# Kernel optimization log

Hardware: AMD Instinct MI355X
Metric: run time of the kernel (lower is better)

Reference implementation:

```python
"""One sandwich-normalised, adaLN-conditioned hybrid decoder layer.

Sub-layer 1 (token mixing, Griffin-style parallel gated merge):
  h = RMSNorm(x) * (1 + scale1(c)) + shift1(c)
  one combined input projection of h -> [gMLP u | gMLP v | MLA q-latent | MLA kv-latent | MLA rotary key | gate_A | gate_B]
  branch A: chunked causal gMLP spatial gating u * (W_s v + b) per 128-position chunk and per channel group
  branch B: multi-head latent attention (low-rank q / kv compression, decoupled shared rotary key), causal
  merged = sigmoid(gate_A) * proj_A(A) + sigmoid(gate_B) * proj_B(B); y = merged @ W_out
  x = x + gate1(c) * RMSNorm_post(y)
Sub-layer 2 (channel mixing): gated MLP with causal depthwise conv (width 3) between up-projection and activation,
  with the same sandwich-norm + adaLN modulation.
Inputs: x (BATCH, SEQ, D_MODEL) f32, c (BATCH, D_MODEL) f32, positions (BATCH, SEQ) int32, plus parameters.
Output: (BATCH, SEQ, D_MODEL).
"""
import jax, jax.numpy as jnp
from jax import lax
import numpy as np

D_MODEL = 2048
BATCH = 8
SEQ = 2048
DEPTH = 1

GM_WIDTH = 2048
CHUNK = 128
GM_GROUPS = 16
GM_GROUP_DIM = GM_WIDTH // GM_GROUPS
MLA_HEADS = 16
Q_LORA = 512
KV_LORA = 256
QK_NOPE = 128
QK_ROPE = 64
V_HEAD = 128
ROPE_THETA = 10000.0
Q_BLOCK = 128
D_FF = 5632
CONV_W = 3
EPS = 1e-6
N_MOD = 6
IN_SIZES = (GM_WIDTH, GM_WIDTH, Q_LORA, KV_LORA, QK_ROPE, D_MODEL, D_MODEL)
IN_COLS = sum(IN_SIZES)
IN_SPLITS = tuple(int(s) for s in np.cumsum(IN_SIZES)[:-1])


def rmsnorm(x, g):
    xf = x.astype(jnp.float32)
    y = xf * lax.rsqrt(jnp.mean(xf * xf, axis=-1, keepdims=True) + EPS)
    return (y * g.astype(jnp.float32)).astype(x.dtype)


def layernorm(x, g, b):
    xf = x.astype(jnp.float32)
    mu = jnp.mean(xf, axis=-1, keepdims=True)
    var = jnp.mean(jnp.square(xf - mu), axis=-1, keepdims=True)
    y = (xf - mu) * lax.rsqrt(var + EPS)
    return (y * g.astype(jnp.float32) + b.astype(jnp.float32)).astype(x.dtype)


def rope_tables(positions, dtype):
    inv = ROPE_THETA ** (-jnp.arange(0, QK_ROPE, 2, dtype=jnp.float32) / QK_ROPE)
    ang = positions.astype(jnp.float32)[..., None] * inv
    return jnp.cos(ang).astype(dtype), jnp.sin(ang).astype(dtype)


def apply_rope(x, cos, sin):
    x1, x2 = jnp.split(x, 2, axis=-1)
    return jnp.concatenate([x1 * cos - x2 * sin, x2 * cos + x1 * sin], axis=-1)


def gmlp_spatial_gating(u, v, ln_g, ln_b, w_s, b_s):
    B, S, _ = v.shape
    v = layernorm(v, ln_g, ln_b)
    v = v.reshape(B, S // CHUNK, CHUNK, GM_GROUPS, GM_GROUP_DIM)
    mask = jnp.tril(jnp.ones((CHUNK, CHUNK), dtype=w_s.dtype))
    mixed = jnp.einsum('bnpgd,gqp->bnqgd', v, w_s * mask) + b_s.T[None, None, :, :, None]
    return u * mixed.reshape(B, S, GM_WIDTH)


def mla_attention(q_lat, kv_lat, k_pe, positions, q_norm_g, w_uq, kv_norm_g, w_ukv):
    B, S, _ = q_lat.shape
    q = (rmsnorm(q_lat, q_norm_g) @ w_uq).reshape(B, S, MLA_HEADS, QK_NOPE + QK_ROPE)
    kv = (rmsnorm(kv_lat, kv_norm_g) @ w_ukv).reshape(B, S, MLA_HEADS, QK_NOPE + V_HEAD)
    q_nope, q_pe = q[..., :QK_NOPE], q[..., QK_NOPE:]
    k_nope, v = kv[..., :QK_NOPE], kv[..., QK_NOPE:]
    cos, sin = rope_tables(positions, q.dtype)
    q_pe = apply_rope(q_pe, cos[:, :, None], sin[:, :, None])
    k_pe = apply_rope(k_pe, cos, sin)
    q = jnp.concatenate([q_nope, q_pe], axis=-1)
    k = jnp.concatenate([k_nope, jnp.broadcast_to(k_pe[:, :, None], (B, S, MLA_HEADS, QK_ROPE))], axis=-1)
    scale = (QK_NOPE + QK_ROPE) ** -0.5
    n_blocks = S // Q_BLOCK
    q_blocks = q.reshape(B, n_blocks, Q_BLOCK, MLA_HEADS, QK_NOPE + QK_ROPE).transpose(1, 0, 2, 3, 4)
    key_pos = jnp.arange(S)

    def attend(args):
        qb, i = args
        s = jnp.einsum('bqhd,bkhd->bhqk', qb, k).astype(jnp.float32) * scale
        q_pos = i * Q_BLOCK + jnp.arange(Q_BLOCK)
        causal = key_pos[None, :] <= q_pos[:, None]
        s = jnp.where(causal[None, None], s, -1e30)
        p = jax.nn.softmax(s, axis=-1).astype(v.dtype)
        return jnp.einsum('bhqk,bkhd->bqhd', p, v)

    o = lax.map(attend, (q_blocks, jnp.arange(n_blocks)))
    return o.transpose(1, 0, 2, 3, 4).reshape(B, S, MLA_HEADS * V_HEAD)


def causal_dwconv(h, w, b):
    S = h.shape[1]
    hp = jnp.pad(h, ((0, 0), (CONV_W - 1, 0), (0, 0)))
    return sum(w[k] * hp[:, k:k + S] for k in range(CONV_W)) + b


def setup_inputs(seed: int = 0) -> dict:
    key = jax.random.key(seed)
    ks = jax.random.split(key, 32)
    f32 = jnp.float32
    nrm = lambda k, shape, s: jax.random.normal(k, shape, f32) * s
    gain = lambda k, n: 1.0 + 0.02 * jax.random.normal(k, (n,), f32)
    offset = jax.random.randint(ks[2], (BATCH, 1), 0, 4096, dtype=jnp.int32)
    positions = (jnp.arange(SEQ, dtype=jnp.int32)[None, :] + offset).astype(jnp.int32)
    return {
        "x": nrm(ks[0], (BATCH, SEQ, D_MODEL), 1.0),
        "c": nrm(ks[1], (BATCH, D_MODEL), 1.0),
        "positions": positions,
        "w_ada": nrm(ks[3], (D_MODEL, N_MOD * D_MODEL), 0.5 * D_MODEL ** -0.5),
        "b_ada": nrm(ks[4], (N_MOD * D_MODEL,), 0.01),
        "pre_norm1_g": gain(ks[5], D_MODEL),
        "w_in": nrm(ks[6], (D_MODEL, IN_COLS), D_MODEL ** -0.5),
        "gm_ln_g": gain(ks[7], GM_WIDTH),
        "gm_ln_b": nrm(ks[8], (GM_WIDTH,), 0.01),
        "gm_w_s": nrm(ks[9], (GM_GROUPS, CHUNK, CHUNK), CHUNK ** -0.5),
        "gm_b_s": 1.0 + 0.02 * jax.random.normal(ks[10], (GM_GROUPS, CHUNK), f32),
        "w_branch_a": nrm(ks[11], (GM_WIDTH, D_MODEL), GM_WIDTH ** -0.5),
        "q_norm_g": gain(ks[12], Q_LORA),
        "w_uq": nrm(ks[13], (Q_LORA, MLA_HEADS * (QK_NOPE + QK_ROPE)), Q_LORA ** -0.5),
        "kv_norm_g": gain(ks[14], KV_LORA),
        "w_ukv": nrm(ks[15], (KV_LORA, MLA_HEADS * (QK_NOPE + V_HEAD)), KV_LORA ** -0.5),
        "w_branch_b": nrm(ks[16], (MLA_HEADS * V_HEAD, D_MODEL), (MLA_HEADS * V_HEAD) ** -0.5),
        "w_out": nrm(ks[17], (D_MODEL, D_MODEL), D_MODEL ** -0.5),
        "post_norm1_g": gain(ks[18], D_MODEL),
        "pre_norm2_g": gain(ks[19], D_MODEL),
        "w_up": nrm(ks[20], (D_MODEL, 2 * D_FF), D_MODEL ** -0.5),
        "conv_w": nrm(ks[21], (CONV_W, 2 * D_FF), CONV_W ** -0.5),
        "conv_b": nrm(ks[22], (2 * D_FF,), 0.01),
        "w_down": nrm(ks[23], (D_FF, D_MODEL), D_FF ** -0.5),
        "post_norm2_g": gain(ks[24], D_MODEL),
    }


def reference(x, c, positions, w_ada, b_ada, pre_norm1_g, w_in, gm_ln_g, gm_ln_b, gm_w_s, gm_b_s,
              w_branch_a, q_norm_g, w_uq, kv_norm_g, w_ukv, w_branch_b, w_out, post_norm1_g,
              pre_norm2_g, w_up, conv_w, conv_b, w_down, post_norm2_g):
    B = x.shape[0]
    mod = (jax.nn.silu(c) @ w_ada + b_ada).reshape(B, N_MOD, D_MODEL)
    shift1, scale1, gate1 = mod[:, None, 0], mod[:, None, 1], mod[:, None, 2]
    shift2, scale2, gate2 = mod[:, None, 3], mod[:, None, 4], mod[:, None, 5]

    for _ in range(DEPTH):
        h = rmsnorm(x, pre_norm1_g) * (1.0 + scale1) + shift1
        z = h @ w_in
        u, v, q_lat, kv_lat, k_pe, g_a, g_b = jnp.split(z, IN_SPLITS, axis=-1)
        y_a = gmlp_spatial_gating(jax.nn.gelu(u), jax.nn.gelu(v), gm_ln_g, gm_ln_b, gm_w_s, gm_b_s) @ w_branch_a
        y_b = mla_attention(q_lat, kv_lat, k_pe, positions, q_norm_g, w_uq, kv_norm_g, w_ukv) @ w_branch_b
        merged = jax.nn.sigmoid(g_a) * y_a + jax.nn.sigmoid(g_b) * y_b
        x = x + gate1 * rmsnorm(merged @ w_out, post_norm1_g)

        h = rmsnorm(x, pre_norm2_g) * (1.0 + scale2) + shift2
        up = causal_dwconv(h @ w_up, conv_w, conv_b)
        gate_h, val_h = jnp.split(up, 2, axis=-1)
        ffn = (jax.nn.silu(gate_h) * val_h) @ w_down
        x = x + gate2 * rmsnorm(ffn, post_norm2_g)
    return x
```

## Files before the change

### kernel.hip

```cpp
#include <hip/hip_runtime.h>
#include <hip/hip_cooperative_groups.h>
#include <cstdio>
#include <cstdint>
#include <cmath>
namespace cg = cooperative_groups;
#ifndef MK_LAUNCHES
#define MK_LAUNCHES 1
#endif
namespace pg8 {
#define PG8_LAS __attribute__((address_space(3)))
typedef unsigned short bf16_t;
typedef short bf16x8 __attribute__((ext_vector_type(8)));
typedef float f32x4 __attribute__((ext_vector_type(4)));
typedef unsigned u32x4 __attribute__((ext_vector_type(4)));
constexpr int BM = 256, BK = 64, HALF = 128, HTB = HALF * BK * 2  , STAGE_BYTES = 8 * HTB, NXCD = 8, WGM = 8;

__host__ __device__ __forceinline__ int lds_byte(int r, int c) { const int st = (r >> 4) * 2 + (c >> 5), rr = r & 15, cc = c & 31, ob = rr * 64 + cc * 2; return st * 1024 + (ob ^ (((ob >> 9) & 1) << 5)); }
__host__ __device__ __forceinline__ void stage_rc(int b, int& R, int& C) { const int st = b / 1024, sb = b % 1024, swz = sb ^ (((sb >> 9) & 1) << 5); R = (st >> 1) * 16 + swz / 64; C = (st & 1) * 32 + (swz % 64) / 2; }
__host__ __device__ __forceinline__ int perm32(int rho) { const int n = rho >> 4, i = rho & 15; return 8 * (i >> 2) + 4 * n + (i & 3); }

struct Unit { int pm, pn; };
struct Gemm { const bf16_t* A; const bf16_t* Bt; int M, N, K, lda, kpairA; };

struct StaticOrder {
    int nM, nN, nwg, G, c;
    __host__ __device__ void init(int M, int N, int G_, int c_) { nM = M / BM; nN = N / BM; nwg = nM * nN; G = G_; c = c_; }
    __host__ __device__ bool next(int i, Unit& u) const {
        const long L = (long)i * G + c; if (L >= nwg) return false;
        int wgid = (int)L; { const int q = nwg / NXCD, r = nwg % NXCD, xcd = wgid % NXCD, off = wgid / NXCD; wgid = (xcd < r ? xcd * (q + 1) : r * (q + 1) + (xcd - r) * q) + off; }
        const int nig = WGM * nN, gid = wgid / nig, fm = gid * WGM, gsz = (nM - fm) < WGM ? (nM - fm) : WGM;
        u.pm = fm + ((wgid % nig) % gsz); u.pn = (wgid % nig) / gsz; return true;
    }
    __device__ __forceinline__ void a_ready(const Unit&) const {}
    __device__ __forceinline__ void done(const Unit&) const {}
};


typedef unsigned u32x2 __attribute__((ext_vector_type(2)));
__device__ __forceinline__ unsigned cvt_pk_bf16(float lo, float hi) { unsigned r; asm("v_cvt_pk_bf16_f32 %0, %1, %2" : "=v"(r) : "v"(lo), "v"(hi)); return r; }
__device__ __forceinline__ float bf_lo(unsigned w) { return __uint_as_float(w << 16); }
__device__ __forceinline__ float bf_hi(unsigned w) { return __uint_as_float(w & 0xffff0000u); }
__device__ __forceinline__ float gelu_tanh(float v) { const float t = v * (1.0f + 0.044715f * v * v); const float e = __builtin_amdgcn_exp2f(-2.3022081986f * t); return v * __builtin_amdgcn_rcpf(1.0f + e); }
__device__ __forceinline__ float sigmoid_f(float v) { return __builtin_amdgcn_rcpf(1.0f + __builtin_amdgcn_exp2f(-1.4426950409f * v)); }
__device__ __forceinline__ u32x4 pack8(f32x4 a, f32x4 b) { u32x4 w; w.x = cvt_pk_bf16(a[0], a[1]); w.y = cvt_pk_bf16(a[2], a[3]); w.z = cvt_pk_bf16(b[0], b[1]); w.w = cvt_pk_bf16(b[2], b[3]); return w; }

struct EpiIn {
    static constexpr bool PERM = true, AFTER_DRAIN = false;
    bf16_t *GU, *GV, *SGA, *SGB, *QL, *KVL, *KPE; float *STV, *STQ, *STKV; const float *COS, *SIN;
    __device__ __forceinline__ void operator()(const f32x4 (&acc)[2][2][4][2], const Unit& u, int wr, int wc, int fr, int fq) const {
        const int pn = u.pn, row0 = u.pm * BM + wr * 64 + fr, cw = wc * 32 + 8 * fq;
        if (pn >= 16 && pn < 19) {
            bf16_t* base = pn < 18 ? QL : KVL; const int ld = pn < 18 ? 512 : 256, ct = pn == 17 ? 256 : 0; float* st = pn < 18 ? STQ : STKV;
#pragma unroll
            for (int ai = 0; ai < 2; ++ai)
#pragma unroll
                for (int m = 0; m < 4; ++m) { const int row = row0 + ai * HALF + m * 16; float ss = 0.f;
#pragma unroll
                    for (int bj = 0; bj < 2; ++bj) { const u32x4 w = pack8(acc[ai][bj][m][0], acc[ai][bj][m][1]); *(u32x4*)(base + (size_t)row * ld + ct + cw + bj * HALF) = w;
                        ss += (bf_lo(w.x) * bf_lo(w.x) + bf_hi(w.x) * bf_hi(w.x)) + (bf_lo(w.y) * bf_lo(w.y) + bf_hi(w.y) * bf_hi(w.y)) + (bf_lo(w.z) * bf_lo(w.z) + bf_hi(w.z) * bf_hi(w.z)) + (bf_lo(w.w) * bf_lo(w.w) + bf_hi(w.w) * bf_hi(w.w)); }
                    ss += __shfl_xor(ss, 16); ss += __shfl_xor(ss, 32);
                    if (fq == 0) unsafeAtomicAdd(st + row, ss); }
        } else if (pn == 19) {
            if (wc < 2) { const int i0 = 4 * (4 * wc + fq);
#pragma unroll
                for (int ai = 0; ai < 2; ++ai)
#pragma unroll
                    for (int m = 0; m < 4; ++m) { const int row = row0 + ai * HALF + m * 16;
                        const size_t ti = ((size_t)((((row >> 5) * 2 + (i0 >> 4)) * 2 + ((i0 >> 3) & 1)) * 32 + (row & 31)) << 3) + (i0 & 7);
                        const f32x4 c = *(const f32x4*)(COS + ti), sn = *(const f32x4*)(SIN + ti), x1 = acc[ai][0][m][0], x2 = acc[ai][0][m][1];
                        const f32x4 o1 = x1 * c - x2 * sn, o2 = x2 * c + x1 * sn;
                        u32x2 w1, w2; w1.x = cvt_pk_bf16(o1[0], o1[1]); w1.y = cvt_pk_bf16(o1[2], o1[3]); w2.x = cvt_pk_bf16(o2[0], o2[1]); w2.y = cvt_pk_bf16(o2[2], o2[3]);
                        *(u32x2*)(KPE + (size_t)row * 64 + i0) = w1; *(u32x2*)(KPE + (size_t)row * 64 + 32 + i0) = w2; } }
        } else {
            bf16_t* base; int ct; bool sg;
            if (pn < 8) { base = GU; ct = pn * 256; sg = false; } else if (pn < 16) { base = GV; ct = (pn - 8) * 256; sg = false; }
            else if (pn < 28) { base = SGA; ct = (pn - 20) * 256; sg = true; } else { base = SGB; ct = (pn - 28) * 256; sg = true; }
            const bool stat = pn >= 8 && pn < 16;
#pragma unroll
            for (int ai = 0; ai < 2; ++ai)
#pragma unroll
                for (int m = 0; m < 4; ++m) { const int row = row0 + ai * HALF + m * 16; bf16_t* rowp = base + (size_t)row * 2048 + ct + cw; float s1 = 0.f, s2 = 0.f;
#pragma unroll
                    for (int bj = 0; bj < 2; ++bj) { f32x4 v0 = acc[ai][bj][m][0], v1 = acc[ai][bj][m][1];
                        if (sg) {
#pragma unroll
                            for (int j = 0; j < 4; ++j) { v0[j] = sigmoid_f(v0[j]); v1[j] = sigmoid_f(v1[j]); }
                        } else {
#pragma unroll
                            for (int j = 0; j < 4; ++j) { v0[j] = gelu_tanh(v0[j]); v1[j] = gelu_tanh(v1[j]); }
                        }
                        const u32x4 w = pack8(v0, v1); *(u32x4*)(rowp + bj * HALF) = w;
                        if (stat) { const float a0 = bf_lo(w.x), a1 = bf_hi(w.x), a2 = bf_lo(w.y), a3 = bf_hi(w.y), a4 = bf_lo(w.z), a5 = bf_hi(w.z), a6 = bf_lo(w.w), a7 = bf_hi(w.w);
                            s1 += ((a0 + a1) + (a2 + a3)) + ((a4 + a5) + (a6 + a7)); s2 += ((a0 * a0 + a1 * a1) + (a2 * a2 + a3 * a3)) + ((a4 * a4 + a5 * a5) + (a6 * a6 + a7 * a7)); } }
                    if (stat) { s1 += __shfl_xor(s1, 16); s1 += __shfl_xor(s1, 32); s2 += __shfl_xor(s2, 16); s2 += __shfl_xor(s2, 32);
                        if (fq == 0) { unsafeAtomicAdd(STV + 2 * row, s1); unsafeAtomicAdd(STV + 2 * row + 1, s2); } } }
        }
    }
};
struct EpiBf16 {
    static constexpr bool PERM = true, AFTER_DRAIN = false;
    bf16_t* O; int ld; float sc; const float* rowss; float invn;
    __device__ __forceinline__ void operator()(const f32x4 (&acc)[2][2][4][2], const Unit& u, int wr, int wc, int fr, int fq) const {
        const int row0 = u.pm * BM + wr * 64 + fr, c0 = u.pn * BM + wc * 32 + 8 * fq;
#pragma unroll
        for (int ai = 0; ai < 2; ++ai)
#pragma unroll
            for (int m = 0; m < 4; ++m) { const int row = row0 + ai * HALF + m * 16; bf16_t* rowp = O + (size_t)row * ld + c0;
                const float scr = rowss ? sc * (1.0f / sqrtf(rowss[row] * invn + 1e-6f)) : sc;
#pragma unroll
                for (int bj = 0; bj < 2; ++bj) *(u32x4*)(rowp + bj * HALF) = pack8(acc[ai][bj][m][0] * scr, acc[ai][bj][m][1] * scr); }
    }
};
struct EpiQ {
    static constexpr bool PERM = true, AFTER_DRAIN = false;
    bf16_t* Q; float sc; const float* rowss; float invn;
    __device__ __forceinline__ void operator()(const f32x4 (&acc)[2][2][4][2], const Unit& u, int wr, int wc, int fr, int fq) const {
        const int row0 = u.pm * BM + wr * 64 + fr, c0 = u.pn * BM + wc * 32 + 8 * fq;
#pragma unroll
        for (int ai = 0; ai < 2; ++ai)
#pragma unroll
            for (int m = 0; m < 4; ++m) { const int row = row0 + ai * HALF + m * 16;
                const float scr = sc * (1.0f / sqrtf(rowss[row] * invn + 1e-6f));
#pragma unroll
                for (int bj = 0; bj < 2; ++bj) { const int col = c0 + bj * HALF, h = col / 192, d = col - h * 192;
                    bf16_t* dst = Q + ((((size_t)((row >> 5) * 16 + h) * 12 + (d >> 4)) * 2 + ((d >> 3) & 1)) * 32 + (row & 31)) * 8;
                    *(u32x4*)dst = pack8(acc[ai][bj][m][0] * scr, acc[ai][bj][m][1] * scr); } }
    }
};
struct EpiKV {
    static constexpr bool PERM = true, AFTER_DRAIN = false;
    bf16_t *KN, *VT; const float* rowss;
    __device__ __forceinline__ void operator()(const f32x4 (&acc)[2][2][4][2], const Unit& u, int wr, int wc, int fr, int fq) const {
        const int h = u.pn, row0 = u.pm * BM + wr * 64 + fr, cw = wc * 32 + 8 * fq;
#pragma unroll
        for (int ai = 0; ai < 2; ++ai)
#pragma unroll
            for (int m = 0; m < 4; ++m) { const int row = row0 + ai * HALF + m * 16; const float scr = 1.0f / sqrtf(rowss[row] * (1.0f / 256.0f) + 1e-6f);
                *(u32x4*)(KN + (size_t)row * 2048 + h * 128 + cw) = pack8(acc[ai][0][m][0] * scr, acc[ai][0][m][1] * scr);
                *(u32x4*)(VT + (size_t)row * 2048 + h * 128 + cw) = pack8(acc[ai][1][m][0] * scr, acc[ai][1][m][1] * scr); }
    }
};
struct EpiMulInPlace {
    static constexpr bool PERM = true, AFTER_DRAIN = false;
    bf16_t* T;
    __device__ __forceinline__ void operator()(const f32x4 (&acc)[2][2][4][2], const Unit& u, int wr, int wc, int fr, int fq) const {
        const int row0 = u.pm * BM + wr * 64 + fr, c0 = u.pn * BM + wc * 32 + 8 * fq;
#pragma unroll
        for (int ai = 0; ai < 2; ++ai)
#pragma unroll
            for (int m = 0; m < 4; ++m) { bf16_t* rowp = T + (size_t)(row0 + ai * HALF + m * 16) * 2048 + c0;
#pragma unroll
                for (int bj = 0; bj < 2; ++bj) { const u32x4 g = *(const u32x4*)(rowp + bj * HALF); const f32x4 v0 = acc[ai][bj][m][0], v1 = acc[ai][bj][m][1];
                    const f32x4 o0 = {bf_lo(g.x) * v0[0], bf_hi(g.x) * v0[1], bf_lo(g.y) * v0[2], bf_hi(g.y) * v0[3]};
                    const f32x4 o1 = {bf_lo(g.z) * v1[0], bf_hi(g.z) * v1[1], bf_lo(g.w) * v1[2], bf_hi(g.w) * v1[3]};
                    *(u32x4*)(rowp + bj * HALF) = pack8(o0, o1); } }
    }
};
struct EpiMerge {
    static constexpr bool PERM = true, AFTER_DRAIN = false;
    bf16_t* T; const bf16_t* G;
    __device__ __forceinline__ void operator()(const f32x4 (&acc)[2][2][4][2], const Unit& u, int wr, int wc, int fr, int fq) const {
        const int row0 = u.pm * BM + wr * 64 + fr, c0 = u.pn * BM + wc * 32 + 8 * fq;
#pragma unroll
        for (int ai = 0; ai < 2; ++ai)
#pragma unroll
            for (int m = 0; m < 4; ++m) { const size_t off = (size_t)(row0 + ai * HALF + m * 16) * 2048 + c0;
#pragma unroll
                for (int bj = 0; bj < 2; ++bj) { const u32x4 t = *(const u32x4*)(T + off + bj * HALF); const u32x4 g = *(const u32x4*)(G + off + bj * HALF);
                    const f32x4 v0 = acc[ai][bj][m][0], v1 = acc[ai][bj][m][1];
                    const f32x4 o0 = {bf_lo(t.x) + bf_lo(g.x) * v0[0], bf_hi(t.x) + bf_hi(g.x) * v0[1], bf_lo(t.y) + bf_lo(g.y) * v0[2], bf_hi(t.y) + bf_hi(g.y) * v0[3]};
                    const f32x4 o1 = {bf_lo(t.z) + bf_lo(g.z) * v1[0], bf_hi(t.z) + bf_hi(g.z) * v1[1], bf_lo(t.w) + bf_lo(g.w) * v1[2], bf_hi(t.w) + bf_hi(g.w) * v1[3]};
                    *(u32x4*)(T + off + bj * HALF) = pack8(o0, o1); } }
    }
};
struct EpiUp {
    static constexpr bool PERM = true, AFTER_DRAIN = false;
    bf16_t *UP, *HALO;
    __device__ __forceinline__ void operator()(const f32x4 (&acc)[2][2][4][2], const Unit& u, int wr, int wc, int fr, int fq) const {
        const int row0 = u.pm * BM + wr * 64 + fr, c0 = u.pn * BM + wc * 32 + 8 * fq;
// ... 171 lines not shown
        LDS_WAIT();
#pragma unroll
        for (int j = 0; j < 8; ++j) { const int n = (lane >> 3) + 8 * j; const LAS unsigned short* p = s16 + (8 * c) * 66 + n;
            u32x4 o; o.x = (unsigned)p[0 * 66] | ((unsigned)p[1 * 66] << 16); o.y = (unsigned)p[2 * 66] | ((unsigned)p[3 * 66] << 16);
            o.z = (unsigned)p[4 * 66] | ((unsigned)p[5 * 66] << 16); o.w = (unsigned)p[6 * 66] | ((unsigned)p[7 * 66] << 16);
            const int rdn = kpe_blk ? rd + 8 * ((n & 31) >> 2) + (n & 3) + ((n >> 5) << 2) : rd + n;
            if (mode == 0 && K != 5632) __builtin_nontemporal_store(o, (u32x4*)(WT + (size_t)rdn * K + k0 + 8 * c)); else *(u32x4*)(WT + (size_t)rdn * K + k0 + 8 * c) = o; }
        LDS_WAIT();
    }
    rot += nitems;
}

__device__ __forceinline__ f32x4 modv(const float* MODP, const float* b_ada, int b, int j, int c) {
    f32x4 v = *(const f32x4*)(b_ada + j * 2048 + c);
#pragma unroll
    for (int kc = 0; kc < 8; ++kc) v += *(const f32x4*)(MODP + (size_t)(kc * 8 + b) * 12288 + j * 2048 + c);
    return v;
}

__device__ __forceinline__ void phase0(const Args& a, LAS unsigned char* lds, int G, int wv) {
    int tid_; asm volatile("v_mbcnt_lo_u32_b32 %0, -1, 0\n\tv_mbcnt_hi_u32_b32 %0, -1, %0" : "=v"(tid_)); tid_ |= (wv << 6); const int tid = tid_, lane = tid & 63, wave = __builtin_amdgcn_readfirstlane(tid >> 6);
    const int gw = blockIdx.x * 8 + wave, NGW = G * 8;
    LAS float* SC = (LAS float*)lds;
    LAS float* scr = (LAS float*)(lds + 65536 + wave * 8448);
    const float* cin = (const float*)a.in[1];
    for (int idx = tid; idx < 8 * 2048; idx += 512) { const int b = idx >> 11, k = idx & 2047; const float v = cin[idx]; SC[k * 8 + b] = v / (1.0f + __expf(-v)); }
    __syncthreads();
    {
        const float* w_ada = (const float*)a.in[3]; float* MODP = (float*)(a.ws + WS_MODP);
        for (int it = gw; it < 384 * 5; it += NGW) {
            if (it % 5) continue;
            const int item = it / 5, nch = item % 48, kch = item / 48, n0 = nch * 256 + lane * 4;
            f32x4 acc[8];
#pragma unroll
            for (int b = 0; b < 8; ++b) acc[b] = (f32x4){0.f, 0.f, 0.f, 0.f};
            const float* wp = w_ada + (size_t)(kch * 256) * 12288 + n0;
#pragma unroll 8
            for (int k = 0; k < 256; ++k) {
                const f32x4 w = __builtin_nontemporal_load((const f32x4*)(wp + (size_t)k * 12288));
                const f32x4 s0 = *(const LAS f32x4*)(SC + (kch * 256 + k) * 8), s1 = *(const LAS f32x4*)(SC + (kch * 256 + k) * 8 + 4);
                acc[0] += w * s0[0]; acc[1] += w * s0[1]; acc[2] += w * s0[2]; acc[3] += w * s0[3];
                acc[4] += w * s1[0]; acc[5] += w * s1[1]; acc[6] += w * s1[2]; acc[7] += w * s1[3];
            }
#pragma unroll
            for (int b = 0; b < 8; ++b) *(f32x4*)(MODP + (size_t)(kch * 8 + b) * 12288 + n0) = acc[b];
        }
    }
    {
        const int* pos = (const int*)a.in[2]; float* COS = (float*)(a.ws + WS_COS); float* SIN = (float*)(a.ws + WS_SIN);
        for (int idx = blockIdx.x * 512 + tid; idx < M_ * 32; idx += G * 512) {
            const int row = idx >> 5, i = idx & 31;
            const float ang = (float)pos[row] * a.inv[i];
            const double turns = (double)ang * 0.15915494309189535; const float fr = (float)(turns - __builtin_rint(turns));
            const int nidx = (((((row >> 5) * 2 + (i >> 4)) * 2 + ((i >> 3) & 1)) * 32 + (row & 31)) << 3) + (i & 7);
            COS[nidx] = __builtin_amdgcn_cosf(fr); SIN[nidx] = __builtin_amdgcn_sinf(fr);
        }
    }
    int rot = 0, tgw = gw, TNGW = NGW; bool conv = true;
    if (NGW == 2048) { const int nmb = (gw + 4) / 5 < 384 ? (gw + 4) / 5 : 384; conv = !((gw % 5 == 0) && (gw / 5 < 384)); tgw = gw - nmb; TNGW = 2048 - 384; }
    if (conv) {
    transpose_matrix((const float*)a.in[6], 2048, 9024, (bf16_t*)(a.ws + WS_WIN), 1, scr, lane, tgw, TNGW, rot);
    transpose_matrix((const float*)a.in[11], 2048, 2048, (bf16_t*)(a.ws + WS_WA), 0, scr, lane, tgw, TNGW, rot);
    transpose_matrix((const float*)a.in[16], 2048, 2048, (bf16_t*)(a.ws + WS_WB), 0, scr, lane, tgw, TNGW, rot);
    transpose_matrix((const float*)a.in[17], 2048, 2048, (bf16_t*)(a.ws + WS_WOUT), 0, scr, lane, tgw, TNGW, rot);
    transpose_matrix((const float*)a.in[13], 512, 3072, (bf16_t*)(a.ws + WS_WUQ), 0, scr, lane, tgw, TNGW, rot, (const float*)a.in[12]);
    transpose_matrix((const float*)a.in[15], 256, 4096, (bf16_t*)(a.ws + WS_WUKV), 0, scr, lane, tgw, TNGW, rot, (const float*)a.in[14]);
    }
    { u32x4* z = (u32x4*)(a.ws + WS_STAT); const u32x4 zz = {0u, 0u, 0u, 0u};
      for (int idx = blockIdx.x * 512 + tid; idx < 4 * M_ * 4 / 16; idx += G * 512) z[idx] = zz; }
    { u32x4* z = (u32x4*)((bf16_t*)(a.ws + WS_WIN) + (size_t)4928 * 2048); const u32x4 zz = {0u, 0u, 0u, 0u};
      for (int idx = blockIdx.x * 512 + tid; idx < 192 * 2048 / 8; idx += G * 512) z[idx] = zz; }
}

__device__ __forceinline__ void phase1(const Args& a, LAS unsigned char* lds, int G, int wv) {
    int tid_; asm volatile("v_mbcnt_lo_u32_b32 %0, -1, 0\n\tv_mbcnt_hi_u32_b32 %0, -1, %0" : "=v"(tid_)); tid_ |= (wv << 6); const int tid = tid_, lane = tid & 63, wave = __builtin_amdgcn_readfirstlane(tid >> 6);
    const float* x = (const float*)a.in[0]; const float* b_ada = (const float*)a.in[4]; const float* g1 = (const float*)a.in[5];
    const float* MODP = (const float*)(a.ws + WS_MODP); bf16_t* H1 = (bf16_t*)a.out;
    LAS f32x4* A1 = (LAS f32x4*)lds; LAS f32x4* B1 = (LAS f32x4*)(lds + 8192);
    for (int r0 = blockIdx.x * 64; r0 < M_; r0 += G * 64) {
        const int b = r0 >> 11;
        __syncthreads();
        { const int c = tid * 4; const f32x4 sc = modv(MODP, b_ada, b, 1, c), sh = modv(MODP, b_ada, b, 0, c), g = *(const f32x4*)(g1 + c);
          A1[tid] = g * (sc + 1.0f); B1[tid] = sh; }
        __syncthreads();
        _Pragma("unroll 1") for (int rr = 0; rr < 8; ++rr) {
            const int row = r0 + wave * 8 + rr; const f32x4* xr = (const f32x4*)(x + (size_t)row * 2048);
            f32x4 v[8]; float ss = 0.f;
#pragma unroll
            for (int j = 0; j < 8; ++j) { v[j] = __builtin_nontemporal_load(&xr[lane + 64 * j]); ss += (v[j][0] * v[j][0] + v[j][1] * v[j][1]) + (v[j][2] * v[j][2] + v[j][3] * v[j][3]); }
            const float rstd = 1.0f / sqrtf(wave_sum(ss) * (1.0f / 2048.0f) + EPS_);
            u32x2* o = (u32x2*)(H1 + (size_t)row * 2048);
#pragma unroll
            for (int j = 0; j < 8; ++j) { const f32x4 h = v[j] * rstd * A1[lane + 64 * j] + B1[lane + 64 * j]; u32x2 w; w.x = cvt_pk_bf16(h[0], h[1]); w.y = cvt_pk_bf16(h[2], h[3]); o[lane + 64 * j] = w; }
        }
    }
}

__device__ __forceinline__ void mix_phase(const Args& a, LAS unsigned char* lds, int G, int wv, size_t aa_out = WS_D) {
    int tid_; asm volatile("v_mbcnt_lo_u32_b32 %0, -1, 0\n\tv_mbcnt_hi_u32_b32 %0, -1, %0" : "=v"(tid_)); tid_ |= (wv << 6); const int tid = tid_, lane = tid & 63, w = __builtin_amdgcn_readfirstlane(tid >> 6);
    const float* Ws = (const float*)a.in[9]; const float* bs = (const float*)a.in[10];
    const bf16_t* VN = (const bf16_t*)(a.ws + WS_E); bf16_t* GU = (bf16_t*)(a.ws + WS_D);
    const float* STV = (const float*)(a.ws + WS_STAT); const float* lng = (const float*)a.in[7]; const float* lnb = (const float*)a.in[8];
    LAS unsigned char* Wl = lds; LAS unsigned char* Vl = lds + 34816;
    int gl = -1;
    for (int it = blockIdx.x; it < 2048; it += G) {
        const int g = it & 15, bc = it >> 4, r0 = (bc >> 4) * 2048 + (bc & 15) * 128, c0 = g * 128;
        __syncthreads();
        if (g != gl) { gl = g;
#pragma unroll
            for (int i = 0; i < 8; ++i) { const int idx4 = tid + 512 * i, q = idx4 >> 5, p4 = (idx4 & 31) * 4; f32x4 wv = *(const f32x4*)(Ws + (size_t)g * 16384 + q * 128 + p4);
#pragma unroll
                for (int j = 0; j < 4; ++j) if (p4 + j > q) wv[j] = 0.f;
                u32x2 o; o.x = cvt_pk_bf16(wv[0], wv[1]); o.y = cvt_pk_bf16(wv[2], wv[3]); *(LAS u32x2*)(Wl + q * 272 + p4 * 2) = o; } }
#pragma unroll
        for (int i = 0; i < 4; ++i) { const int id = tid + 512 * i, p = id >> 4, dc = id & 15; const u32x4 vr = *(const u32x4*)(VN + (size_t)(r0 + p) * 2048 + c0 + dc * 8);
            const float mean = STV[2 * (r0 + p)] * (1.0f / 2048.0f), rstd = 1.0f / sqrtf(fmaxf(STV[2 * (r0 + p) + 1] * (1.0f / 2048.0f) - mean * mean, 0.f) + EPS_);
            const f32x4 g0 = *(const f32x4*)(lng + c0 + dc * 8), g1 = *(const f32x4*)(lng + c0 + dc * 8 + 4), b0 = *(const f32x4*)(lnb + c0 + dc * 8), b1 = *(const f32x4*)(lnb + c0 + dc * 8 + 4);
            const f32x4 x0 = {bf_lo(vr.x), bf_hi(vr.x), bf_lo(vr.y), bf_hi(vr.y)}, x1 = {bf_lo(vr.z), bf_hi(vr.z), bf_lo(vr.w), bf_hi(vr.w)};
            const u32x4 v = pack8((x0 - mean) * rstd * g0 + b0, (x1 - mean) * rstd * g1 + b1);
            LAS unsigned short* vd = (LAS unsigned short*)(Vl + (dc * 8) * 272 + p * 2);
            vd[0 * 136] = (unsigned short)(v.x & 0xffffu); vd[1 * 136] = (unsigned short)(v.x >> 16); vd[2 * 136] = (unsigned short)(v.y & 0xffffu); vd[3 * 136] = (unsigned short)(v.y >> 16);
            vd[4 * 136] = (unsigned short)(v.z & 0xffffu); vd[5 * 136] = (unsigned short)(v.z >> 16); vd[6 * 136] = (unsigned short)(v.w & 0xffffu); vd[7 * 136] = (unsigned short)(v.w >> 16); }
        __syncthreads();
        f32x4 acc[8];
#pragma unroll
        for (int mb = 0; mb < 8; ++mb) acc[mb] = (f32x4){0.f, 0.f, 0.f, 0.f};
        const int nks = (w >> 1) + 1;
        for (int ks = 0; ks < nks; ++ks) {
            const bf16x8 bw = *(const LAS bf16x8*)(Wl + (16 * w + (lane & 15)) * 272 + ks * 64 + (lane >> 4) * 16);
#pragma unroll
            for (int mb = 0; mb < 8; ++mb) { const bf16x8 av = *(const LAS bf16x8*)(Vl + (16 * mb + (lane & 15)) * 272 + ks * 64 + (lane >> 4) * 16);
                acc[mb] = __builtin_amdgcn_mfma_f32_16x16x32_bf16(av, bw, acc[mb], 0, 0, 0); }
        }
        const int q = lane & 15, quad = lane >> 4, row = r0 + 16 * w + q; const float bias = bs[g * 128 + 16 * w + q];
#pragma unroll
        for (int mb = 0; mb < 8; ++mb) { u32x2* p = (u32x2*)(GU + (size_t)row * 2048 + c0 + 16 * mb + 4 * quad); const u32x2 uu = *p; p = (u32x2*)((bf16_t*)(a.ws + aa_out) + (size_t)row * 2048 + c0 + 16 * mb + 4 * quad);
            u32x2 o; o.x = cvt_pk_bf16(bf_lo(uu.x) * (acc[mb][0] + bias), bf_hi(uu.x) * (acc[mb][1] + bias)); o.y = cvt_pk_bf16(bf_lo(uu.y) * (acc[mb][2] + bias), bf_hi(uu.y) * (acc[mb][3] + bias)); *p = o; }
    }
    __syncthreads();
}

__device__ __forceinline__ void att_glds16(const void* gsrc, unsigned lds_dst) { unsigned keep;
    asm volatile("s_mov_b32 %0, m0\n\ts_mov_b32 m0, %2\n\ts_nop 0\n\tglobal_load_lds_dwordx4 %1, off\n\ts_mov_b32 m0, %0" : "=&s"(keep) : "v"(gsrc), "s"(lds_dst) : "memory"); }
constexpr int AK_PITCH = 400, AV_PITCH = 320, AK_BYTES = 64 * AK_PITCH, AV_BYTES = 64 * AV_PITCH;
typedef short att_v4i16 __attribute__((ext_vector_type(4)));
__device__ __forceinline__ void attn_unit(int bh, int qb, const bf16_t* Q, const bf16_t* KN, const bf16_t* KPE, const bf16_t* VT, const float* COS, const float* SIN, bf16_t* O, LAS unsigned char* lds, int wv) {
    int tid_; asm volatile("v_mbcnt_lo_u32_b32 %0, -1, 0\n\tv_mbcnt_hi_u32_b32 %0, -1, %0" : "=v"(tid_)); tid_ |= (wv << 6); const int tid = tid_, lane = tid & 63, wid = __builtin_amdgcn_readfirstlane(tid >> 6), r32 = lane & 31, hi = lane >> 5;
    const int b = bh >> 4, h = bh & 15, q0 = qb * 256;
    const size_t rowbase = (size_t)b * 2048;
    const int qrow = q0 + 32 * wid + r32;
    const unsigned lds0 = (unsigned)(uintptr_t)lds;
    const bf16_t* csrc[6]; int cstep[6]; unsigned cdst[6];
#pragma unroll
    for (int i = 0; i < 6; ++i) { int id = wid + 8 * i; if (id > 44) id = 44;
        if (id < 25) { const int c = id * 1024 + 16 * lane, row = c / AK_PITCH, col = c % AK_PITCH;
            if (col < 256) { csrc[i] = KN + (rowbase + row) * 2048 + h * 128 + (col >> 1); cstep[i] = 64 * 2048; }
            else if (col < 384) { csrc[i] = KPE + (rowbase + row) * 64 + ((col - 256) >> 1); cstep[i] = 64 * 64; }
            else { csrc[i] = KN + (rowbase + row) * 2048 + h * 128; cstep[i] = 64 * 2048; }
            cdst[i] = (unsigned)(id * 1024); }
        else { const int c = (id - 25) * 1024 + 16 * lane, row = c / AV_PITCH, col = c % AV_PITCH;
            csrc[i] = VT + (rowbase + row) * 2048 + h * 128 + (col < 256 ? (col >> 1) : 0); cstep[i] = 64 * 2048;
            cdst[i] = (unsigned)(3 * AK_BYTES + (id - 25) * 1024); } }
    const int NT = (q0 + 256) / 64;
#define ATT_ISSUE(tt, slot) do { _Pragma("unroll") for (int i_ = 0; i_ < 6; ++i_) { \
        const unsigned dst_ = lds0 + cdst[i_] + (unsigned)(slot) * (unsigned)((wid + 8 * i_ < 25) ? AK_BYTES : AV_BYTES); \
        att_glds16(csrc[i_] + (size_t)(tt) * cstep[i_], (unsigned)__builtin_amdgcn_readfirstlane(dst_)); } } while (0)
    ATT_ISSUE(0, 0); ATT_ISSUE(1, 1);
    bf16x8 qf[12];
    { const size_t rb = (rowbase + q0 + 32 * wid) >> 5;
      const bf16_t* qp = Q + ((((rb * 16 + h) * 12) * 2 + hi) * 32 + r32) * 8;
#pragma unroll
      for (int d0 = 0; d0 < 12; ++d0) qf[d0] = *(const bf16x8*)(qp + (size_t)d0 * 512);
#pragma unroll
      for (int e = 0; e < 2; ++e) { const size_t ti = (((rb * 2 + e) * 2 + hi) * 32 + r32) * 8; const float* cp = COS + ti; const float* sp = SIN + ti;
          const f32x4 c0 = *(const f32x4*)cp, c1 = *(const f32x4*)(cp + 4), s0 = *(const f32x4*)sp, s1 = *(const f32x4*)(sp + 4);
          const u32x4 x1 = __builtin_bit_cast(u32x4, qf[8 + e]), x2 = __builtin_bit_cast(u32x4, qf[10 + e]); u32x4 n1, n2;
#define ROPE2(W1, W2, O1, O2, CA, SA, CB, SB) { const float a1 = bf_lo(W1), a2 = bf_lo(W2), b1 = bf_hi(W1), b2 = bf_hi(W2); \
              O1 = cvt_pk_bf16(a1 * (CA) - a2 * (SA), b1 * (CB) - b2 * (SB)); O2 = cvt_pk_bf16(a2 * (CA) + a1 * (SA), b2 * (CB) + b1 * (SB)); }
          ROPE2(x1.x, x2.x, n1.x, n2.x, c0[0], s0[0], c0[1], s0[1]); ROPE2(x1.y, x2.y, n1.y, n2.y, c0[2], s0[2], c0[3], s0[3]);
          ROPE2(x1.z, x2.z, n1.z, n2.z, c1[0], s1[0], c1[1], s1[1]); ROPE2(x1.w, x2.w, n1.w, n2.w, c1[2], s1[2], c1[3], s1[3]);
#undef ROPE2
          qf[8 + e] = __builtin_bit_cast(bf16x8, n1); qf[10 + e] = __builtin_bit_cast(bf16x8, n2); } }
    asm volatile("s_waitcnt vmcnt(0)\n\ts_barrier" ::: "memory");
    f32x16 o[4];
#pragma unroll
    for (int d0 = 0; d0 < 4; ++d0)
#pragma unroll
        for (int r = 0; r < 16; ++r) o[d0][r] = 0.f;
    float m_run = -1e30f, l_run = 0.f;
    int s0i = 0, s1i = 1, s2 = 2;
    for (int t = 0; t < NT; ++t) {
        const bool more2 = t + 2 < NT;
        if (more2) ATT_ISSUE(t + 2, s2);
        const int buf = s0i;
        if (64 * t <= q0 + 32 * wid + 31) {
            const LAS unsigned char* kb = lds + buf * AK_BYTES + r32 * AK_PITCH + hi * 16;
            f32x16 s0, s1;
#pragma unroll
            for (int r = 0; r < 16; ++r) { s0[r] = 0.f; s1[r] = 0.f; }
#pragma unroll
            for (int d0 = 0; d0 < 12; ++d0) { const bf16x8 k0 = *(const LAS bf16x8*)(kb + d0 * 32), k1 = *(const LAS bf16x8*)(kb + 32 * AK_PITCH + d0 * 32);
                s0 = __builtin_amdgcn_mfma_f32_32x32x16_bf16(k0, qf[d0], s0, 0, 0, 0); s1 = __builtin_amdgcn_mfma_f32_32x32x16_bf16(k1, qf[d0], s1, 0, 0, 0); }
            if (t >= NT - 4) {
                const int kv0 = 64 * t + 4 * hi;
#pragma unroll
                for (int r = 0; r < 16; ++r) { const int kv = kv0 + (r & 3) + 8 * (r >> 2); if (kv > qrow) s0[r] = -1e30f; if (kv + 32 > qrow) s1[r] = -1e30f; }
            }
            float mx = s0[0];
#pragma unroll
            for (int r = 1; r < 16; ++r) mx = fmaxf(mx, s0[r]);
#pragma unroll
            for (int r = 0; r < 16; ++r) mx = fmaxf(mx, s1[r]);
            mx = fmaxf(mx, __shfl_xor(mx, 32));
            const bool grow = mx > m_run + 6.0f;
            if (__builtin_amdgcn_ballot_w64(grow) != 0ull) {
                const float m_new = grow ? mx : m_run, alpha = __builtin_amdgcn_exp2f(m_run - m_new); m_run = m_new; l_run *= alpha;
#pragma unroll
                for (int d0 = 0; d0 < 4; ++d0)
#pragma unroll
                    for (int r = 0; r < 16; ++r) o[d0][r] *= alpha;
            }
            float ls = 0.f;
#pragma unroll
            for (int r = 0; r < 16; ++r) { s0[r] = __builtin_amdgcn_exp2f(s0[r] - m_run); s1[r] = __builtin_amdgcn_exp2f(s1[r] - m_run); ls += s0[r] + s1[r]; }
            l_run += ls;
            bf16x8 pf[4];
            { u32x4 w;
// ... 191 lines not shown
            asm volatile("s_waitcnt vmcnt(0)" ::: "memory");
            const unsigned og = xb_add(&bar[XB_TOP], 1u);
            const unsigned tg = og / nx;
            if (og + 1u == (tg + 1u) * nx) xb_add(&bar[XB_TOPGEN], 1u);
            else XB_SPIN(xb_ld(&bar[XB_TOPGEN]) == tg, bar);
            __builtin_amdgcn_fence(__ATOMIC_ACQUIRE, "agent");
            xb_add(&bar[XB_XGEN(x)], 1u);
            asm volatile("s_waitcnt vmcnt(0)" ::: "memory");
        } else {
            XB_SPIN(xb_ld(&bar[XB_XGEN(x)]) == gen, bar);
            __builtin_amdgcn_fence(__ATOMIC_ACQUIRE, "agent");
            asm volatile("s_waitcnt vmcnt(0)" ::: "memory");
        }
    }
    __syncthreads();
}
template <class Epi> __device__ __forceinline__ void run_gemm(LAS unsigned char* lds, const bf16_t* A, const bf16_t* Bt, int N, int K, int lda, int kpairA, const Epi& E, int G, int wv) {
    pg8::Gemm g{A, Bt, M_, N, K, lda, kpairA}; pg8::StaticOrder S; S.init(M_, N, G, (int)blockIdx.x);
    pg8::gemm_phase<Epi, pg8::StaticOrder, true, true>(lds, g, S, E, wv);
}
constexpr int NPHASE = 13;
__global__ void __launch_bounds__(512) fwd_kernel(Args a) {
    extern __shared__ __attribute__((aligned(16))) unsigned char lds_raw[];
    LAS unsigned char* lds = (LAS unsigned char*)lds_raw;
    cg::grid_group grid = cg::this_grid();
    const int G = gridDim.x, lo = a.ph_lo, hi = a.ph_hi, wv = __builtin_amdgcn_readfirstlane((int)threadIdx.x >> 6);
    unsigned char* ws = a.ws;
#ifndef REPEAT_MASK
#define REPEAT_MASK 0
#endif
#define REP(k) ((REPEAT_MASK >> (k)) & 1)
#ifndef PH_MASK
#define PH_MASK 0x1fff
#endif
#define IN(k) (lo <= (k) && (k) < hi && ((PH_MASK >> (k)) & 1))
#define SEAM(k) do { if (IN(k) && IN((k) + 1)) { grid_barrier((unsigned*)ws, xcc, bst, (unsigned)G, wv); } } while (0)
    volatile LAS unsigned* bst = (volatile LAS unsigned*)(lds + LDS_BYTES - 16);
    const unsigned xcc = xb_xcc_id();
    if (threadIdx.x == 0) { bst[0] = 0u; bst[1] = 0u; (void)xb_add(&((unsigned*)ws)[XB_XCNT(xcc)], 1u); }
    __syncthreads();
    if (lo < 0) grid.sync();
    if (IN(0)) for (int rep_ = 0; rep_ <= REP(0); ++rep_) { __syncthreads(); phase0(a, lds, G, wv); }
    SEAM(0);
    if (IN(1)) for (int rep_ = 0; rep_ <= REP(1); ++rep_) { __syncthreads(); phase1(a, lds, G, wv); }
    SEAM(1);
    if (IN(2)) for (int rep_ = 0; rep_ <= REP(2); ++rep_) { __syncthreads(); pg8::EpiIn E{(bf16_t*)(ws + WS_D), (bf16_t*)(ws + WS_E), (bf16_t*)(ws + WS_F), (bf16_t*)(ws + WS_G), (bf16_t*)(ws + WS_QL), (bf16_t*)(ws + WS_KVL), (bf16_t*)(ws + WS_KPE),
            (float*)(ws + WS_STAT), (float*)(ws + WS_STAT) + 2 * M_, (float*)(ws + WS_STAT) + 3 * M_, (const float*)(ws + WS_COS), (const float*)(ws + WS_SIN)};
        run_gemm(lds, (const bf16_t*)a.out, (const bf16_t*)(ws + WS_WIN), 9216, 2048, 2048, 256, E, G, wv); }
    SEAM(2);
    if (IN(4)) {
        if (REP(13)) mix_phase(a, lds, G, wv, WS_KN);
        mix_phase(a, lds, G, wv);
        for (int rep_ = 0; rep_ <= REP(4); ++rep_) {
        { pg8::EpiQ E{(bf16_t*)a.out, QSCALE, (const float*)(ws + WS_STAT) + 2 * M_, 1.0f / 512.0f}; run_gemm(lds, (const bf16_t*)(ws + WS_QL), (const bf16_t*)(ws + WS_WUQ), 3072, 512, 512, 256, E, G, wv); }
        __syncthreads();
        { pg8::EpiKV E{(bf16_t*)(ws + WS_KN), (bf16_t*)(ws + WS_VT), (const float*)(ws + WS_STAT) + 3 * M_}; run_gemm(lds, (const bf16_t*)(ws + WS_KVL), (const bf16_t*)(ws + WS_WUKV), 4096, 256, 256, 256, E, G, wv); }
        __syncthreads(); }
    }
    SEAM(4);
    if (IN(5)) {
        for (int rep_ = 0; rep_ <= REP(5); ++rep_) attn_phase(a, lds, G, wv);
        __syncthreads();
        { pg8::EpiMulInPlace E{(bf16_t*)(ws + WS_F)}; run_gemm(lds, (const bf16_t*)(ws + WS_D), (const bf16_t*)(ws + WS_WA), 2048, 2048, 2048, 256, E, G, wv); }
    }
    SEAM(5);
    if (IN(6)) { pg8::EpiMerge E{(bf16_t*)(ws + WS_F), (const bf16_t*)(ws + WS_G)}; run_gemm(lds, (const bf16_t*)(ws + WS_E), (const bf16_t*)(ws + WS_WB), 2048, 2048, 2048, 256, E, G, wv); }
    SEAM(6);
    if (IN(7)) for (int rep_ = 0; rep_ <= REP(7); ++rep_) { __syncthreads(); pg8::EpiBf16 E{(bf16_t*)a.out, 4096, 1.0f, nullptr, 0.f};   run_gemm(lds, (const bf16_t*)(ws + WS_F), (const bf16_t*)(ws + WS_WOUT), 2048, 2048, 2048, 256, E, G, wv); }
    SEAM(7);
    if (IN(8)) { if (REP(8)) { phase8(a, lds, G, wv, WS_E); __syncthreads(); } phase8(a, lds, G, wv); }
    SEAM(8);
    if (IN(9)) for (int rep_ = 0; rep_ <= REP(9); ++rep_) { __syncthreads(); pg8::EpiUp E{(bf16_t*)(ws + WS_UP), (bf16_t*)(ws + WS_HALO)}; run_gemm(lds, (const bf16_t*)(ws + WS_D), (const bf16_t*)(ws + WS_WUP), 11264, 2048, 2048, 256, E, G, wv); }
    SEAM(9);
    if (IN(10)) { if (REP(10)) { phase10(a, G, wv, true); __syncthreads(); } phase10(a, G, wv); }
    SEAM(10);
    if (IN(11)) for (int rep_ = 0; rep_ <= REP(11); ++rep_) { __syncthreads(); pg8::EpiBf16 E{(bf16_t*)(ws + WS_D), 2048, 1.0f, nullptr, 0.f}; run_gemm(lds, (const bf16_t*)(ws + WS_UP), (const bf16_t*)(ws + WS_WDOWN), 2048, 5632, 5632, 256, E, G, wv); }
    SEAM(11);
    if (IN(12)) { if (REP(12)) { phase12(a, lds, G, wv, (float*)(ws + WS_UP)); __syncthreads(); } phase12(a, lds, G, wv); }
#undef IN
#undef SEAM
}

extern "C" void kernel_launch(void* const* d_in, const int* in_sizes, int n_in, void* d_out, int out_size, void* d_ws, size_t ws_size, hipStream_t stream) {
    static int grid = 0;
    if (grid == 0) {
        int dev = 0, cus = 0, per_cu = 0;
        hipGetDevice(&dev); hipDeviceGetAttribute(&cus, hipDeviceAttributeMultiprocessorCount, dev);
        if (hipFuncSetAttribute((const void*)fwd_kernel, hipFuncAttributeMaxDynamicSharedMemorySize, LDS_BYTES) != hipSuccess) fprintf(stderr, "kernel_launch: hipFuncSetAttribute failed\n");
        if (hipOccupancyMaxActiveBlocksPerMultiprocessor(&per_cu, (const void*)fwd_kernel, 512, LDS_BYTES) != hipSuccess || per_cu < 1) { fprintf(stderr, "kernel_launch: occupancy query says %d\n", per_cu); per_cu = 1; }
        (void)hipGetLastError();
        if (cus <= 0) cus = 256;
        grid = cus * per_cu;
        if (ws_size < 512 * MiB) fprintf(stderr, "kernel_launch: workspace too small: %zu\n", ws_size);
    }
    if (hipMemsetAsync(d_ws, 0, 16384, stream) != hipSuccess) fprintf(stderr, "kernel_launch: memset failed\n");
    Args a{};
    for (int i = 0; i < 25; ++i) a.in[i] = d_in[i];
    a.out = (float*)d_out; a.ws = (unsigned char*)d_ws;
    for (int i = 0; i < 32; ++i) a.inv[i] = (float)std::pow(10000.0, -(double)i / 32.0);
#if MK_LAUNCHES == 1
    a.ph_lo = 0; a.ph_hi = NPHASE;
    void* args[] = {&a};
    hipError_t e = hipLaunchCooperativeKernel((const void*)fwd_kernel, dim3(grid), dim3(512), args, LDS_BYTES, stream);
    if (e != hipSuccess) fprintf(stderr, "cooperative launch failed: %s (grid %d)\n", hipGetErrorString(e), grid);
#else
    for (int p = 0; p < NPHASE; ++p) { a.ph_lo = p; a.ph_hi = p + 1; hipLaunchKernelGGL(fwd_kernel, dim3(grid), dim3(512), LDS_BYTES, stream, a); }
#endif
// ... 2 lines not shown
```

Measured before the change: 2.441 ms.

## Revert Q and rope tables to row-major; stage gMLP epilogue through LDS

Drops the tiled, attention-friendly layouts for the Q projection output and the cos/sin rope tables and goes back to plain row-major. The Q up-projection now uses the generic bf16 epilogue, and the rope-table writer, the k_pe epilogue and the attention Q loader are updated to match. Separately, the gMLP spatial-gating epilogue now preloads the u rows as 16-byte vectors before the MFMA loop and stages the accumulators through LDS, so the multiply and store use wide coalesced accesses. The cost is strided Q/cos loads in attention (possibly less coalesced) and extra LDS traffic and space in the gMLP step.

Result: no change. 2.435 ms (median of 3 runs) (-0.3%).

```diff
diff --git a/kernel.hip b/kernel.hip
--- a/kernel.hip
+++ b/kernel.hip
@@ -66,8 +66,7 @@
                 for (int ai = 0; ai < 2; ++ai)
 #pragma unroll
                     for (int m = 0; m < 4; ++m) { const int row = row0 + ai * HALF + m * 16;
-                        const size_t ti = ((size_t)((((row >> 5) * 2 + (i0 >> 4)) * 2 + ((i0 >> 3) & 1)) * 32 + (row & 31)) << 3) + (i0 & 7);
-                        const f32x4 c = *(const f32x4*)(COS + ti), sn = *(const f32x4*)(SIN + ti), x1 = acc[ai][0][m][0], x2 = acc[ai][0][m][1];
+                        const f32x4 c = *(const f32x4*)(COS + (size_t)row * 32 + i0), sn = *(const f32x4*)(SIN + (size_t)row * 32 + i0), x1 = acc[ai][0][m][0], x2 = acc[ai][0][m][1];
                         const f32x4 o1 = x1 * c - x2 * sn, o2 = x2 * c + x1 * sn;
                         u32x2 w1, w2; w1.x = cvt_pk_bf16(o1[0], o1[1]); w1.y = cvt_pk_bf16(o1[2], o1[3]); w2.x = cvt_pk_bf16(o2[0], o2[1]); w2.y = cvt_pk_bf16(o2[2], o2[3]);
                         *(u32x2*)(KPE + (size_t)row * 64 + i0) = w1; *(u32x2*)(KPE + (size_t)row * 64 + 32 + i0) = w2; } }
@@ -109,22 +108,6 @@
                 const float scr = rowss ? sc * (1.0f / sqrtf(rowss[row] * invn + 1e-6f)) : sc;
 #pragma unroll
                 for (int bj = 0; bj < 2; ++bj) *(u32x4*)(rowp + bj * HALF) = pack8(acc[ai][bj][m][0] * scr, acc[ai][bj][m][1] * scr); }
-    }
-};
-struct EpiQ {
-    static constexpr bool PERM = true, AFTER_DRAIN = false;
-    bf16_t* Q; float sc; const float* rowss; float invn;
-    __device__ __forceinline__ void operator()(const f32x4 (&acc)[2][2][4][2], const Unit& u, int wr, int wc, int fr, int fq) const {
-        const int row0 = u.pm * BM + wr * 64 + fr, c0 = u.pn * BM + wc * 32 + 8 * fq;
-#pragma unroll
-        for (int ai = 0; ai < 2; ++ai)
-#pragma unroll
-            for (int m = 0; m < 4; ++m) { const int row = row0 + ai * HALF + m * 16;
-                const float scr = sc * (1.0f / sqrtf(rowss[row] * invn + 1e-6f));
-#pragma unroll
-                for (int bj = 0; bj < 2; ++bj) { const int col = c0 + bj * HALF, h = col / 192, d = col - h * 192;
-                    bf16_t* dst = Q + ((((size_t)((row >> 5) * 16 + h) * 12 + (d >> 4)) * 2 + ((d >> 3) & 1)) * 32 + (row & 31)) * 8;
-                    *(u32x4*)dst = pack8(acc[ai][bj][m][0] * scr, acc[ai][bj][m][1] * scr); } }
     }
 };
 struct EpiKV {
@@ -402,8 +385,7 @@
             const int row = idx >> 5, i = idx & 31;
             const float ang = (float)pos[row] * a.inv[i];
             const double turns = (double)ang * 0.15915494309189535; const float fr = (float)(turns - __builtin_rint(turns));
-            const int nidx = (((((row >> 5) * 2 + (i >> 4)) * 2 + ((i >> 3) & 1)) * 32 + (row & 31)) << 3) + (i & 7);
-            COS[nidx] = __builtin_amdgcn_cosf(fr); SIN[nidx] = __builtin_amdgcn_sinf(fr);
+            COS[idx] = __builtin_amdgcn_cosf(fr); SIN[idx] = __builtin_amdgcn_sinf(fr);
         }
     }
     int rot = 0, tgw = gw, TNGW = NGW; bool conv = true;
@@ -472,6 +454,9 @@
             vd[0 * 136] = (unsigned short)(v.x & 0xffffu); vd[1 * 136] = (unsigned short)(v.x >> 16); vd[2 * 136] = (unsigned short)(v.y & 0xffffu); vd[3 * 136] = (unsigned short)(v.y >> 16);
             vd[4 * 136] = (unsigned short)(v.z & 0xffffu); vd[5 * 136] = (unsigned short)(v.z >> 16); vd[6 * 136] = (unsigned short)(v.w & 0xffffu); vd[7 * 136] = (unsigned short)(v.w >> 16); }
         __syncthreads();
+        u32x4 gur[4];
+#pragma unroll
+        for (int i = 0; i < 4; ++i) gur[i] = *(const u32x4*)(GU + (size_t)(r0 + 16 * w + 4 * i + (lane >> 4)) * 2048 + c0 + (lane & 15) * 8);
         f32x4 acc[8];
 #pragma unroll
         for (int mb = 0; mb < 8; ++mb) acc[mb] = (f32x4){0.f, 0.f, 0.f, 0.f};
@@ -482,10 +467,17 @@
             for (int mb = 0; mb < 8; ++mb) { const bf16x8 av = *(const LAS bf16x8*)(Vl + (16 * mb + (lane & 15)) * 272 + ks * 64 + (lane >> 4) * 16);
                 acc[mb] = __builtin_amdgcn_mfma_f32_16x16x32_bf16(av, bw, acc[mb], 0, 0, 0); }
         }
-        const int q = lane & 15, quad = lane >> 4, row = r0 + 16 * w + q; const float bias = bs[g * 128 + 16 * w + q];
-#pragma unroll
-        for (int mb = 0; mb < 8; ++mb) { u32x2* p = (u32x2*)(GU + (size_t)row * 2048 + c0 + 16 * mb + 4 * quad); const u32x2 uu = *p; p = (u32x2*)((bf16_t*)(a.ws + aa_out) + (size_t)row * 2048 + c0 + 16 * mb + 4 * quad);
-            u32x2 o; o.x = cvt_pk_bf16(bf_lo(uu.x) * (acc[mb][0] + bias), bf_hi(uu.x) * (acc[mb][1] + bias)); o.y = cvt_pk_bf16(bf_lo(uu.y) * (acc[mb][2] + bias), bf_hi(uu.y) * (acc[mb][3] + bias)); *p = o; }
+        { const int q = lane & 15, quad = lane >> 4; const float bias = bs[g * 128 + 16 * w + q];
+          LAS unsigned char* stg = lds + 69632 + w * 8448;
+#pragma unroll
+          for (int mb = 0; mb < 8; ++mb) *(LAS f32x4*)(stg + q * 528 + (16 * mb + 4 * quad) * 4) = acc[mb] + bias;
+          asm volatile("s_waitcnt lgkmcnt(0)" ::: "memory");
+#pragma unroll
+          for (int i = 0; i < 4; ++i) { const int rl = 4 * i + (lane >> 4), ch = lane & 15;
+              const f32x4 m0 = *(const LAS f32x4*)(stg + rl * 528 + ch * 32), m1 = *(const LAS f32x4*)(stg + rl * 528 + ch * 32 + 16); const u32x4 uu = gur[i];
+              const f32x4 o0 = {bf_lo(uu.x) * m0[0], bf_hi(uu.x) * m0[1], bf_lo(uu.y) * m0[2], bf_hi(uu.y) * m0[3]}, o1 = {bf_lo(uu.z) * m1[0], bf_hi(uu.z) * m1[1], bf_lo(uu.w) * m1[2], bf_hi(uu.w) * m1[3]};
+              *(u32x4*)((bf16_t*)(a.ws + aa_out) + (size_t)(r0 + 16 * w + rl) * 2048 + c0 + ch * 8) = pack8(o0, o1); }
+          asm volatile("s_waitcnt lgkmcnt(0)" ::: "memory"); }
     }
     __syncthreads();
 }
@@ -517,12 +509,11 @@
         att_glds16(csrc[i_] + (size_t)(tt) * cstep[i_], (unsigned)__builtin_amdgcn_readfirstlane(dst_)); } } while (0)
     ATT_ISSUE(0, 0); ATT_ISSUE(1, 1);
     bf16x8 qf[12];
-    { const size_t rb = (rowbase + q0 + 32 * wid) >> 5;
-      const bf16_t* qp = Q + ((((rb * 16 + h) * 12) * 2 + hi) * 32 + r32) * 8;
-#pragma unroll
-      for (int d0 = 0; d0 < 12; ++d0) qf[d0] = *(const bf16x8*)(qp + (size_t)d0 * 512);
-#pragma unroll
-      for (int e = 0; e < 2; ++e) { const size_t ti = (((rb * 2 + e) * 2 + hi) * 32 + r32) * 8; const float* cp = COS + ti; const float* sp = SIN + ti;
+    { const bf16_t* qp = Q + (rowbase + qrow) * 3072 + h * 192 + 8 * hi;
+#pragma unroll
+      for (int d0 = 0; d0 < 12; ++d0) qf[d0] = *(const bf16x8*)(qp + 16 * d0);
+#pragma unroll
+      for (int e = 0; e < 2; ++e) { const int i0 = 16 * e + 8 * hi; const float* cp = COS + (rowbase + qrow) * 32 + i0; const float* sp = SIN + (rowbase + qrow) * 32 + i0;
           const f32x4 c0 = *(const f32x4*)cp, c1 = *(const f32x4*)(cp + 4), s0 = *(const f32x4*)sp, s1 = *(const f32x4*)(sp + 4);
           const u32x4 x1 = __builtin_bit_cast(u32x4, qf[8 + e]), x2 = __builtin_bit_cast(u32x4, qf[10 + e]); u32x4 n1, n2;
 #define ROPE2(W1, W2, O1, O2, CA, SA, CB, SB) { const float a1 = bf_lo(W1), a2 = bf_lo(W2), b1 = bf_hi(W1), b2 = bf_hi(W2); \
@@ -820,7 +811,7 @@
         if (REP(13)) mix_phase(a, lds, G, wv, WS_KN);
         mix_phase(a, lds, G, wv);
         for (int rep_ = 0; rep_ <= REP(4); ++rep_) {
-        { pg8::EpiQ E{(bf16_t*)a.out, QSCALE, (const float*)(ws + WS_STAT) + 2 * M_, 1.0f / 512.0f}; run_gemm(lds, (const bf16_t*)(ws + WS_QL), (const bf16_t*)(ws + WS_WUQ), 3072, 512, 512, 256, E, G, wv); }
+        { pg8::EpiBf16 E{(bf16_t*)a.out, 3072, QSCALE, (const float*)(ws + WS_STAT) + 2 * M_, 1.0f / 512.0f}; run_gemm(lds, (const bf16_t*)(ws + WS_QL), (const bf16_t*)(ws + WS_WUQ), 3072, 512, 512, 256, E, G, wv); }
         __syncthreads();
         { pg8::EpiKV E{(bf16_t*)(ws + WS_KN), (bf16_t*)(ws + WS_VT), (const float*)(ws + WS_STAT) + 3 * M_}; run_gemm(lds, (const bf16_t*)(ws + WS_KVL), (const bf16_t*)(ws + WS_WUKV), 4096, 256, 256, 256, E, G, wv); }
         __syncthreads(); }
```
